# Performance work log

Hardware: AMD Instinct MI355X
Metric: run time of the kernel (lower is better)

The kernel has to match this reference:

```python
import math
import jax, jax.numpy as jnp
from jax import lax
import numpy as np

D_MODEL = 2048
BATCH = 4
SEQ = 4096
DEPTH = 2

CTX_LEN = 256
GRID_W = 64
NORM_EPS = 1e-6

HY_WIDTH = D_MODEL
HY_EMB = 33
HY_BANDS = (HY_EMB - 1) // 2
HY_FILTER_HIDDEN = 64
HY_FAST_DECAY_PCT = 0.3
HY_SLOW_DECAY_PCT = 1.5
HY_DECAY_TARGET = 1e-2

RET_HEADS = 8
RET_QK_DIM = D_MODEL // RET_HEADS
RET_V_DIM = 2 * D_MODEL // RET_HEADS
RET_QK_WIDTH = RET_HEADS * RET_QK_DIM
RET_V_WIDTH = RET_HEADS * RET_V_DIM
RET_CHUNK = 128
ROPE_BASE = 10000.0

SPLIT_SIZES = (RET_QK_WIDTH, RET_QK_WIDTH, RET_V_WIDTH, RET_V_WIDTH, 3 * HY_WIDTH, HY_WIDTH, 2 * D_MODEL)
IN_WIDTH = sum(SPLIT_SIZES)
ADA_WIDTH = 3 * D_MODEL


def rmsnorm(x, g):
    xf = x.astype(jnp.float32)
    y = xf * lax.rsqrt(jnp.mean(xf * xf, axis=-1, keepdims=True) + NORM_EPS)
    return (y * g.astype(jnp.float32)).astype(x.dtype)


def ada_modulation(cond, ada_w, ada_b):
    mod = jax.nn.silu(cond) @ ada_w + ada_b
    return jnp.split(mod, 3, axis=-1)


def short_conv(u, w, b):
    L = u.shape[1]
    up = jnp.pad(u, ((0, 0), (1, 1), (0, 0)))
    return up[:, 0:L] * w[0] + up[:, 1:L + 1] * w[1] + up[:, 2:L + 2] * w[2] + b


def hyena_filters(L, w1, b1, w2, b2, w3, b3, freq, w_out):
    t = jnp.linspace(0.0, 1.0, L, dtype=jnp.float32)[:, None]
    ang = 2.0 * math.pi * jnp.arange(L, dtype=jnp.float32)[:, None] / L
    f = jnp.linspace(1e-4, HY_BANDS - 1, HY_BANDS, dtype=jnp.float32)[None, :]
    z = jnp.concatenate([t, jnp.cos(f * ang), -jnp.sin(f * ang)], axis=-1).astype(w1.dtype)
    h = jnp.sin(freq * (z @ w1 + b1))
    h = jnp.sin(freq * (h @ w2 + b2))
    h = jnp.sin(freq * (h @ w3 + b3))
    h = (h @ w_out).astype(jnp.float32)
    max_decay = math.log(HY_DECAY_TARGET) / HY_FAST_DECAY_PCT
    min_decay = math.log(HY_DECAY_TARGET) / HY_SLOW_DECAY_PCT
    deltas = jnp.abs(jnp.linspace(min_decay, max_decay, HY_WIDTH, dtype=jnp.float32))
    window = jnp.exp(-t * deltas[None, :])
    return h[:, :HY_WIDTH] * window, h[:, HY_WIDTH:] * window


def fft_long_conv(u, hf, hb):
    L, C = hf.shape
    k = jnp.concatenate([hf, jnp.zeros((1, C), jnp.float32), hb[1:][::-1]], axis=0)
    kf = jnp.fft.rfft(k, n=2 * L, axis=0)
    uf = jnp.fft.rfft(u.astype(jnp.float32), n=2 * L, axis=1)
    y = jnp.fft.irfft(uf * kf[None], n=2 * L, axis=1)[:, :L]
    return y.astype(u.dtype)


def to_heads(u, d):
    B, L, _ = u.shape
    return u.reshape(B, L, RET_HEADS, d).transpose(0, 2, 1, 3).astype(jnp.float32)


def rotary_2d(u, row, col):
    dh = u.shape[-1]
    half, quarter = dh // 2, dh // 4
    inv = 1.0 / (ROPE_BASE ** (jnp.arange(quarter, dtype=jnp.float32) / quarter))

    def rot(part, pos):
        a = pos[:, None] * inv[None, :]
        cos, sin = jnp.cos(a), jnp.sin(a)
        p1, p2 = part[..., :quarter], part[..., quarter:]
        return jnp.concatenate([p1 * cos - p2 * sin, p1 * sin + p2 * cos], axis=-1)

    return jnp.concatenate([rot(u[..., :half], row), rot(u[..., half:], col)], axis=-1)


def retention_scan(q, k, v, log_gamma, s0):
    B, H, L, _ = q.shape
    dv = v.shape[-1]
    n = L // RET_CHUNK

    def chunks(u):
        return u.reshape(B, H, n, RET_CHUNK, u.shape[-1]).transpose(2, 0, 1, 3, 4)

    idx = jnp.arange(RET_CHUNK, dtype=jnp.float32)
    lg = log_gamma.astype(jnp.float32)[:, None]
    diff = idx[:, None] - idx[None, :]
    inner_decay = jnp.where(diff >= 0, jnp.exp(lg[:, :, None] * jnp.maximum(diff, 0.0)), 0.0)
    q_decay = jnp.exp(lg * (idx + 1.0))[:, :, None]
    k_decay = jnp.exp(lg * (RET_CHUNK - 1.0 - idx))[:, :, None]
    chunk_decay = jnp.exp(lg * RET_CHUNK)[:, :, None]

    def step(s, blk):
        qi, ki, vi = blk
        scores = jnp.einsum('bhqd,bhkd->bhqk', qi, ki) * inner_decay
        o = jnp.einsum('bhqk,bhkv->bhqv', scores, vi) + jnp.einsum('bhqd,bhdv->bhqv', qi * q_decay, s)
        s = s * chunk_decay + jnp.einsum('bhkd,bhkv->bhdv', ki * k_decay, vi)
        return s, o

    s, o = lax.scan(step, s0, (chunks(q), chunks(k), chunks(v)))
    return o.transpose(1, 2, 0, 3, 4).reshape(B, H, L, dv), s


def head_rmsnorm(o):
    return o * lax.rsqrt(jnp.mean(o * o, axis=-1, keepdims=True) + NORM_EPS)


def mixer(h, rope_pos, s0_f, s0_b, w_in, conv_w, conv_b, f_w1, f_b1, f_w2, f_b2, f_w3, f_b3,
          f_freq, f_wout, hy_bias, log_decay, w_hy_out, w_ret_out, w_o):
    B, L, _ = h.shape
    points = np.cumsum(SPLIT_SIZES)[:-1].tolist()
    q, k, v, ret_gate, hy_in, hy_gate, merge_gate = jnp.split(h @ w_in, points, axis=-1)

    hf, hb = hyena_filters(L, f_w1, f_b1, f_w2, f_b2, f_w3, f_b3, f_freq, f_wout)
    hv, hx0, hx1 = jnp.split(short_conv(hy_in, conv_w, conv_b), 3, axis=-1)
    hv = hv * hx1
    hv = fft_long_conv(hv, hf, hb) + hy_bias * hv
    hy_y = hv * hx0

    q = to_heads(q, RET_QK_DIM)
    k = to_heads(k, RET_QK_DIM) * (RET_QK_DIM ** -0.5)
    v = to_heads(v, RET_V_DIM)
    if rope_pos is not None:
        q = rotary_2d(q, rope_pos[0], rope_pos[1])
        k = rotary_2d(k, rope_pos[0], rope_pos[1])
    o_f, s_f = retention_scan(q, k, v, log_decay[0], s0_f)
    o_b, s_b = retention_scan(jnp.flip(q, 2), jnp.flip(k, 2), jnp.flip(v, 2), log_decay[1], s0_b)
    o = head_rmsnorm(o_f + jnp.flip(o_b, 2))
    ret_y = o.transpose(0, 2, 1, 3).reshape(B, L, RET_V_WIDTH).astype(h.dtype)

    g_hy, g_ret = jnp.split(merge_gate, 2, axis=-1)
    hy_out = (hy_y * jax.nn.silu(hy_gate)) @ w_hy_out
    ret_out = (ret_y * jax.nn.silu(ret_gate)) @ w_ret_out
    out = (jax.nn.sigmoid(g_hy) * hy_out + jax.nn.sigmoid(g_ret) * ret_out) @ w_o
    return out, s_f, s_b


def context_states(h_ctx, w_in, log_decay):
    kv = h_ctx @ w_in[:, RET_QK_WIDTH:2 * RET_QK_WIDTH + RET_V_WIDTH]
    k, v = jnp.split(kv, [RET_QK_WIDTH], axis=-1)
    k = to_heads(k, RET_QK_DIM) * (RET_QK_DIM ** -0.5)
    v = to_heads(v, RET_V_DIM)
    L = k.shape[2]
    pos = jnp.arange(L, dtype=jnp.float32)
    w_f = jnp.exp(log_decay[0][:, None] * (L - 1.0 - pos))
    w_b = jnp.exp(log_decay[1][:, None] * pos)
    s_f = jnp.einsum('bhld,hl,bhlv->bhdv', k, w_f, v)
    s_b = jnp.einsum('bhld,hl,bhlv->bhdv', k, w_b, v)
    return s_f, s_b


def setup_inputs(seed: int = 0) -> dict:
    key = jax.random.key(seed)
    ks = jax.random.split(key, 24)
    f32 = jnp.float32

    def nrm(k, shape, s):
        return jax.random.normal(k, shape, f32) * s

    base_decay = np.log(-np.log(1.0 - 2.0 ** (-5.0 - np.arange(RET_HEADS)))).astype(np.float32)
    return {
        "x": nrm(ks[0], (BATCH, SEQ, D_MODEL), 1.0),
        "c": nrm(ks[1], (BATCH, D_MODEL), 1.0),
        "ctx": nrm(ks[2], (BATCH, CTX_LEN, D_MODEL), 1.0),
        "c_ctx": nrm(ks[3], (D_MODEL,), 1.0),
        "ln_g": 1.0 + nrm(ks[4], (DEPTH, D_MODEL), 0.02),
        "ada_w": nrm(ks[5], (DEPTH, D_MODEL, ADA_WIDTH), 0.5 * D_MODEL ** -0.5),
        "ada_b": nrm(ks[6], (DEPTH, ADA_WIDTH), 0.02),
        "w_in": nrm(ks[7], (DEPTH, D_MODEL, IN_WIDTH), D_MODEL ** -0.5),
        "hy_conv_w": nrm(ks[8], (DEPTH, 3, 3 * HY_WIDTH), 3.0 ** -0.5),
        "hy_conv_b": nrm(ks[9], (DEPTH, 3 * HY_WIDTH), 0.02),
        "hy_filt_w1": nrm(ks[10], (DEPTH, HY_EMB, HY_FILTER_HIDDEN), HY_EMB ** -0.5),
        "hy_filt_b1": nrm(ks[11], (DEPTH, HY_FILTER_HIDDEN), 0.02),
        "hy_filt_w2": nrm(ks[12], (DEPTH, HY_FILTER_HIDDEN, HY_FILTER_HIDDEN), HY_FILTER_HIDDEN ** -0.5),
        "hy_filt_b2": nrm(ks[13], (DEPTH, HY_FILTER_HIDDEN), 0.02),
        "hy_filt_w3": nrm(ks[14], (DEPTH, HY_FILTER_HIDDEN, HY_FILTER_HIDDEN), HY_FILTER_HIDDEN ** -0.5),
        "hy_filt_b3": nrm(ks[15], (DEPTH, HY_FILTER_HIDDEN), 0.02),
        "hy_filt_freq": 1.0 + nrm(ks[16], (DEPTH, HY_FILTER_HIDDEN), 0.02),
        "hy_filt_wout": nrm(ks[17], (DEPTH, HY_FILTER_HIDDEN, 2 * HY_WIDTH), 0.2 * HY_FILTER_HIDDEN ** -0.5),
        "hy_bias": nrm(ks[18], (DEPTH, HY_WIDTH), 0.1),
        "ret_decay": jnp.asarray(base_decay)[None, None, :] + nrm(ks[19], (DEPTH, 2, RET_HEADS), 0.01),
        "w_hy_out": nrm(ks[20], (DEPTH, HY_WIDTH, D_MODEL), HY_WIDTH ** -0.5),
        "w_ret_out": nrm(ks[21], (DEPTH, RET_V_WIDTH, D_MODEL), RET_V_WIDTH ** -0.5),
        "w_o": nrm(ks[22], (DEPTH, D_MODEL, D_MODEL), D_MODEL ** -0.5),
        "final_g": 1.0 + nrm(ks[23], (D_MODEL,), 0.02),
    }


def reference(x, c, ctx, c_ctx, ln_g, ada_w, ada_b, w_in, hy_conv_w, hy_conv_b, hy_filt_w1,
              hy_filt_b1, hy_filt_w2, hy_filt_b2, hy_filt_w3, hy_filt_b3, hy_filt_freq,
              hy_filt_wout, hy_bias, ret_decay, w_hy_out, w_ret_out, w_o, final_g):
    B, L, _ = x.shape
    rows = L // GRID_W
    row = jnp.repeat(jnp.arange(rows, dtype=jnp.float32), GRID_W)
    col = jnp.tile(jnp.arange(GRID_W, dtype=jnp.float32), rows)
    zero_state = jnp.zeros((B, RET_HEADS, RET_QK_DIM, RET_V_DIM), jnp.float32)

    for i in range(DEPTH):
        log_decay = -jnp.exp(ret_decay[i].astype(jnp.float32))
        mixer_params = (w_in[i], hy_conv_w[i], hy_conv_b[i], hy_filt_w1[i], hy_filt_b1[i],
                        hy_filt_w2[i], hy_filt_b2[i], hy_filt_w3[i], hy_filt_b3[i],
                        hy_filt_freq[i], hy_filt_wout[i], hy_bias[i], log_decay,
                        w_hy_out[i], w_ret_out[i], w_o[i])

        sh_c, sc_c, g_c = ada_modulation(c_ctx[None, None, :], ada_w[i], ada_b[i])
        h_ctx = rmsnorm(ctx, ln_g[i]) * (1.0 + sc_c) + sh_c
        if i < DEPTH - 1:
            out_c, s_ctx_f, s_ctx_b = mixer(h_ctx, None, zero_state, zero_state, *mixer_params)
            ctx_next = ctx + g_c * out_c
        else:
            s_ctx_f, s_ctx_b = context_states(h_ctx, w_in[i], log_decay)
            ctx_next = ctx

        sh, sc, g = ada_modulation(c[:, None, :], ada_w[i], ada_b[i])
        h = rmsnorm(x, ln_g[i]) * (1.0 + sc) + sh
        out, _, _ = mixer(h, (row, col), s_ctx_f, s_ctx_b, *mixer_params)
        x = x + g * out
        ctx = ctx_next

    return rmsnorm(x, final_g)
```

## Files before the change

kernel.hip:

```cpp
#include <hip/hip_runtime.h>
#include <hip/hip_cooperative_groups.h>
#include <cstdio>
namespace cg = cooperative_groups;
#ifndef PROBE
#define PROBE 0
#endif

typedef unsigned short bf16_t;
typedef short bf16x8 __attribute__((ext_vector_type(8)));
typedef float f32x4 __attribute__((ext_vector_type(4)));
typedef float f32x16 __attribute__((ext_vector_type(16)));
typedef unsigned u32x4 __attribute__((ext_vector_type(4)));
typedef unsigned u32x2 __attribute__((ext_vector_type(2)));
#define DI __device__ __forceinline__

DI int otid(int wid) { int t; asm volatile("v_mbcnt_lo_u32_b32 %0, -1, 0\n\tv_mbcnt_hi_u32_b32 %0, -1, %0" : "=v"(t)); return wid * 64 + t; }
DI float wsum(float v, int lane) {
#pragma unroll
  for (int o = 32; o > 0; o >>= 1) v += __int_as_float(__builtin_amdgcn_ds_bpermute((lane ^ o) << 2, __float_as_int(v)));
  return v; }
DI float bf2f(bf16_t u) { return __uint_as_float(((unsigned)u) << 16); }
typedef __bf16 bf16v2 __attribute__((ext_vector_type(2)));
typedef float f32v2 __attribute__((ext_vector_type(2)));
DI unsigned pk2(float lo, float hi) { f32v2 v = {lo, hi}; bf16v2 b = __builtin_convertvector(v, bf16v2); return __builtin_bit_cast(unsigned, b); }
DI bf16_t f2bf(float f) { return (bf16_t)(pk2(f, 0.f) & 0xffffu); }
DI float lo2f(unsigned u) { return __uint_as_float(u << 16); }
DI float hi2f(unsigned u) { return __uint_as_float(u & 0xffff0000u); }
DI float sigmoidf_(float v) { return 1.f / (1.f + __expf(-v)); }
DI float siluf_(float v) { return v / (1.f + __expf(-v)); }

constexpr int DM = 2048, NB = 4, SEQ = 4096, CTXL = 256, NLAT = NB * SEQ, NCTX = NB * CTXL, MT = NLAT + NCTX;
constexpr int INW = 24576, NH = 8, DK = 256, DV = 512, TT = SEQ + CTXL;
constexpr int LOFF = 4128, GLEN = 8320;      constexpr size_t G_LAYER = ((size_t)2048 * 8320 * 2 + 255) & ~(size_t)255;
constexpr int USTR = 6560;

constexpr size_t AL(size_t x) { return (x + 255) & ~(size_t)255; }
constexpr size_t OFF_WTIN = 0;
constexpr size_t OFF_WTHY = OFF_WTIN + AL((size_t)INW * DM * 2);
constexpr size_t OFF_WTRET = OFF_WTHY + AL((size_t)DM * DM * 2);
constexpr size_t OFF_WTO = OFF_WTRET + AL((size_t)DM * 4096 * 2);
constexpr size_t OFF_G = OFF_WTO + AL((size_t)DM * DM * 2);
constexpr size_t OFF_GC = OFF_G + 2 * AL((size_t)DM * GLEN * 2);
constexpr size_t OFF_MOD = OFF_GC + AL((size_t)DM * 512 * 4);
constexpr size_t OFF_H = OFF_MOD + AL((size_t)2 * 5 * 6144 * 4);
constexpr size_t OFF_PQ = OFF_H + AL((size_t)MT * DM * 2);
constexpr size_t OFF_PK = OFF_PQ + AL((size_t)MT * DM * 2);
constexpr size_t OFF_PV = OFF_PK + AL((size_t)MT * DM * 2);
constexpr size_t OFF_PRG = OFF_PV + AL((size_t)MT * 4096 * 2);
constexpr size_t OFF_PHY = OFF_PRG + AL((size_t)MT * 4096 * 2);
constexpr size_t OFF_PHG = OFF_PHY + AL((size_t)MT * 6144 * 2);
constexpr size_t OFF_PMG = OFF_PHG + AL((size_t)MT * DM * 2);
constexpr size_t OFF_KT = OFF_PMG + AL((size_t)MT * 4096 * 2);
constexpr size_t OFF_VT = OFF_KT + AL((size_t)NB * NH * DK * TT * 2);
constexpr size_t OFF_UT = OFF_VT + AL((size_t)NB * NH * DV * TT * 2);
constexpr size_t OFF_UTC = OFF_UT + AL((size_t)DM * NB * SEQ * 2);
constexpr size_t OFF_HV = OFF_UTC + AL((size_t)DM * NB * CTXL * 2);
constexpr size_t OFF_HX0 = OFF_HV + AL((size_t)MT * DM * 2);
constexpr size_t OFF_CTXR = OFF_HX0 + AL((size_t)MT * DM * 2);
constexpr size_t WS_NEED = OFF_CTXR + AL((size_t)NCTX * DM * 4);
constexpr size_t OFF_OF = OFF_PV, OFF_OB = OFF_PHY, OFF_T1 = OFF_PHY + AL((size_t)MT * 4096 * 2);

struct Params {
  const float *x, *c, *ctx, *c_ctx, *ln_g, *ada_w, *ada_b, *w_in, *conv_w, *conv_b, *fw1, *fb1, *fw2, *fb2, *fw3, *fb3, *ffreq, *fwout, *hy_bias, *ret_decay, *w_hy_out, *w_ret_out, *w_o, *final_g;
  float* out;
  unsigned char* ws;
  int wid, pad_;
};

namespace pg8 {
#define PG8_LAS __attribute__((address_space(3)))
constexpr int BM = 256, BK = 64, HALF = 128, HTB = HALF * BK * 2, STAGE_BYTES = 8 * HTB, NXCD = 8, WGM = 8;
__host__ __device__ __forceinline__ int lds_byte(int r, int c) { const int st = (r >> 4) * 2 + (c >> 5), rr = r & 15, cc = c & 31, ob = rr * 64 + cc * 2; return st * 1024 + (ob ^ (((ob >> 9) & 1) << 5)); }
__host__ __device__ __forceinline__ void stage_rc(int b, int& R, int& C) { const int st = b / 1024, sb = b % 1024, swz = sb ^ (((sb >> 9) & 1) << 5); R = (st >> 1) * 16 + swz / 64; C = (st & 1) * 32 + (swz % 64) / 2; }
__host__ __device__ __forceinline__ int perm32(int rho) { const int n = rho >> 4, i = rho & 15; return 8 * (i >> 2) + 4 * n + (i & 3); }
struct Unit { int pm, pn; };
struct Gemm { const bf16_t* A; const bf16_t* Bt; int M, N, K, wid; };
struct Order {
    int nM, nN, nwg, G, c, nx_m, nx_n, x_pn0;
    __device__ void init(int nM_, int nN_, int G_, int c_, int nx_m_, int nx_n_, int x_pn0_) { nM = nM_; nN = nN_; nwg = nM * nN; G = G_; c = c_; nx_m = nx_m_; nx_n = nx_n_; x_pn0 = x_pn0_; }
    __device__ bool next(int i, Unit& u) const {
        const long L = (long)i * G + c;
        if (L >= nwg) { const int e = (int)(L - nwg); if (e >= nx_m * nx_n) return false; u.pm = nM + e % nx_m; u.pn = x_pn0 + e / nx_m; return true; }
        int wgid = (int)L; { const int q = nwg / NXCD, r = nwg % NXCD, xcd = wgid % NXCD, off = wgid / NXCD; wgid = (xcd < r ? xcd * (q + 1) : r * (q + 1) + (xcd - r) * q) + off; }
// ... 326 lines not shown
}
__device__ void phase_final(const Params& p) {
  const int lane = otid(p.wid) & 63, gw = blockIdx.x * 8 + (otid(p.wid) >> 6), nw = gridDim.x * 8;
  for (int r = gw; r < NLAT; r += nw) {
    float* src = p.out + (size_t)r * 2048; float4 v[8]; float ss = 0.f;
#pragma unroll
    for (int i = 0; i < 8; ++i) { v[i] = *(const float4*)(src + i * 256 + lane * 4); ss += v[i].x * v[i].x + v[i].y * v[i].y + v[i].z * v[i].z + v[i].w * v[i].w; }
    ss = wsum(ss, lane);
    const float rs = rsqrtf(ss * (1.f / 2048.f) + 1e-6f);
#pragma unroll
    for (int i = 0; i < 8; ++i) { const int col = i * 256 + lane * 4; const float4 g = *(const float4*)(p.final_g + col); float4 o; o.x = v[i].x * rs * g.x; o.y = v[i].y * rs * g.y; o.z = v[i].z * rs * g.z; o.w = v[i].w * rs * g.w; *(float4*)(src + col) = o; }
  }
}

DI void tok_tile(int tk, int& b, int& t0, bool& isctx) { if (tk < 256) { b = tk >> 6; t0 = (tk & 63) * 64; isctx = false; } else { b = (tk - 256) >> 2; t0 = ((tk - 256) & 3) * 64; isctx = true; } }
DI int tok_row(int b, int t, bool isctx) { return isctx ? NLAT + b * CTXL + t : b * SEQ + t; }

__device__ void phase_prep(const Params& p, int l, unsigned char* shm, int mask) {
  const int tid = otid(p.wid), lane = tid & 63;
  float2* cs = (float2*)shm;
  unsigned char* reg2 = shm + 32768;
  for (int i = tid; i < 4096; i += 512) { const int pos = i >> 6, j = i & 63; const float inv = 1.f / powf(10000.f, (float)j / 64.f); float s, c; sincosf((float)pos * inv, &s, &c); cs[i] = make_float2(c, s); }
  __syncthreads();
  if (mask & 1) { bf16_t* PQ = (bf16_t*)(p.ws + OFF_PQ); const int gw = blockIdx.x * 8 + (tid >> 6), nw = gridDim.x * 8;
#pragma unroll 2
    for (int r = gw; r < NLAT; r += nw) { const int t = r & 4095, rp = t >> 6, cp = t & 63; bf16_t* row = PQ + (size_t)r * 2048;
#pragma unroll
      for (int e = 0; e < 2; ++e) { const int cmb = lane + 64 * e, hh = cmb >> 4, hf = (cmb >> 3) & 1, j8 = (cmb & 7) * 8; bf16_t* q = row + hh * 256 + hf * 128 + j8;
        const u32x4 a = *(const u32x4*)q, bq = *(const u32x4*)(q + 64); const float2* cp2 = cs + (hf ? cp : rp) * 64 + j8; u32x4 oa, ob;
#pragma unroll
        for (int w = 0; w < 4; ++w) { const float2 v0 = cp2[2 * w], v1 = cp2[2 * w + 1]; const float p10 = lo2f(a[w]), p11 = hi2f(a[w]), p20 = lo2f(bq[w]), p21 = hi2f(bq[w]);
          oa[w] = pk2(p10 * v0.x - p20 * v0.y, p11 * v1.x - p21 * v1.y); ob[w] = pk2(p10 * v0.y + p20 * v0.x, p11 * v1.y + p21 * v1.x); }
        *(u32x4*)q = oa; *(u32x4*)(q + 64) = ob; } } }
  if (mask & 2) { unsigned* tl = (unsigned*)reg2;
    bf16_t* tls = (bf16_t*)reg2;
    u32x4 pre[4];
#define PB_DECODE(it_) const int tk = (it_) / 24, sub = (it_) % 24; int b, t0; bool isctx; tok_tile(tk, b, t0, isctx); \
      bf16_t* src; int ld, co; bf16_t* dst; const bool isk = sub < 8; \
      if (isk) { src = (bf16_t*)(p.ws + OFF_PK); ld = 2048; co = sub * 256; dst = (bf16_t*)(p.ws + OFF_KT) + (size_t)((b * 8 + sub) * 256) * TT; } \
      else { const int hh = (sub - 8) >> 1, hf = (sub - 8) & 1; src = (bf16_t*)(p.ws + OFF_PV); ld = 4096; co = hh * 512 + hf * 256; dst = (bf16_t*)(p.ws + OFF_VT) + (size_t)((b * 8 + hh) * 512 + hf * 256) * TT; } \
      const int row0 = tok_row(b, t0, isctx), tt0 = isctx ? t0 : CTXL + t0;
#define PB_LOAD(it_) do { PB_DECODE(it_) (void)dst; (void)tt0; _Pragma("unroll") for (int e = 0; e < 4; ++e) { const int id = tid + 512 * e, row = id >> 5, pc = id & 31; pre[e] = *(const u32x4*)(src + (size_t)(row0 + row) * ld + co + pc * 8); } } while (0)
    const int nit = 272 * 24;
    if ((int)blockIdx.x < nit) PB_LOAD((int)blockIdx.x);
    for (int it = blockIdx.x; it < nit; it += gridDim.x) {
      PB_DECODE(it)
#pragma unroll
      for (int e = 0; e < 4; ++e) { const int id = tid + 512 * e, row = id >> 5, pc = id & 31; unsigned* d = tl + row * 129 + pc * 4; d[0] = pre[e][0]; d[1] = pre[e][1]; d[2] = pre[e][2]; d[3] = pre[e][3]; }
      if (it + (int)gridDim.x < nit) PB_LOAD(it + (int)gridDim.x);
      __syncthreads();
      if (isk && !isctx) {
#pragma unroll 4
        for (int e = 0; e < 16; ++e) { const int id = tid + 512 * e, tok = id >> 7, pr = id & 127, hf = pr >> 6, j = pr & 63; const int t = t0 + tok;
          const float2 v = cs[(hf ? (t & 63) : (t >> 6)) * 64 + j]; bf16_t* q = tls + tok * 258 + hf * 128 + j;
          const float p1 = bf2f(q[0]), p2 = bf2f(q[64]); q[0] = f2bf(p1 * v.x - p2 * v.y); q[64] = f2bf(p1 * v.y + p2 * v.x); }
        __syncthreads();
#pragma unroll
        for (int e = 0; e < 4; ++e) { const int id = tid + 512 * e, row = id >> 5, pc = id & 31; const unsigned* d = tl + row * 129 + pc * 4; u32x4 v; v[0] = d[0]; v[1] = d[1]; v[2] = d[2]; v[3] = d[3];
          *(u32x4*)(src + (size_t)(row0 + row) * ld + co + pc * 8) = v; }
      }
      { const int d2 = tid & 127, tg = (tid >> 7) * 16; unsigned w[16];
#pragma unroll
        for (int e = 0; e < 16; ++e) w[e] = tl[(tg + e) * 129 + d2];
#pragma unroll
        for (int q = 0; q < 2; ++q) { u32x4 o0, o1;
#pragma unroll
          for (int e = 0; e < 4; ++e) { const unsigned x = w[q * 8 + 2 * e], y = w[q * 8 + 2 * e + 1]; o0[e] = (x & 0xffffu) | (y << 16); o1[e] = (x >> 16) | (y & 0xffff0000u); }
          *(u32x4*)(dst + (size_t)(2 * d2) * TT + tt0 + tg + q * 8) = o0; *(u32x4*)(dst + (size_t)(2 * d2 + 1) * TT + tt0 + tg + q * 8) = o1; } }
      __syncthreads();
    }
#undef PB_DECODE
#undef PB_LOAD
  }
  if (mask & 4) { float* in = (float*)reg2;
    bf16_t* ut = (bf16_t*)(reg2 + 3 * 66 * 64 * 4);
    const bf16_t* PHY = (const bf16_t*)(p.ws + OFF_PHY); bf16_t* HV = (bf16_t*)(p.ws + OFF_HV); bf16_t* HX0 = (bf16_t*)(p.ws + OFF_HX0);
    const float* cw = p.conv_w + (size_t)l * 3 * 6144; const float* cb = p.conv_b + (size_t)l * 6144;
    const int nit = ((l == 0) ? 272 : 256) * 32;
    u32x4 pre[4];
#define PC_DECODE(it_) const int tk = (it_) >> 5, c0 = ((it_) & 31) * 64; int b, t0; bool isctx; tok_tile(tk, b, t0, isctx); const int Ls = isctx ? CTXL : SEQ; const int row0 = tok_row(b, t0, isctx);
#define PC_LOAD(it_) do { PC_DECODE(it_) _Pragma("unroll") for (int e = 0; e < 4; ++e) { const int id = tid + 512 * e; const int pi = id / 528, rem = id % 528, rr = rem >> 3, pc = rem & 7; const int t = t0 - 1 + rr; \
        u32x4 v; v[0] = 0u; v[1] = 0u; v[2] = 0u; v[3] = 0u; if (id < 1584 && t >= 0 && t < Ls) v = *(const u32x4*)(PHY + (size_t)(row0 - 1 + rr) * 6144 + pi * 2048 + c0 + pc * 8); pre[e] = v; } } while (0)
    if ((int)blockIdx.x < nit) PC_LOAD((int)blockIdx.x);
    for (int it = blockIdx.x; it < nit; it += gridDim.x) {
      PC_DECODE(it) (void)Ls;
#pragma unroll
      for (int e = 0; e < 4; ++e) { const int id = tid + 512 * e; if (id < 1584) { const int pi = id / 528, rem = id % 528, rr = rem >> 3, pc = rem & 7; const u32x4 v = pre[e];
        float* d = in + (pi * 66 + rr) * 64 + pc * 8;
        *(float4*)d = make_float4(lo2f(v[0]), hi2f(v[0]), lo2f(v[1]), hi2f(v[1])); *(float4*)(d + 4) = make_float4(lo2f(v[2]), hi2f(v[2]), lo2f(v[3]), hi2f(v[3])); } }
      if (it + (int)gridDim.x < nit) PC_LOAD(it + (int)gridDim.x);
      __syncthreads();
      { const int cg8 = (tid & 7) * 8, tok = tid >> 3;
        float cv[3][8];
#pragma unroll
        for (int pi = 0; pi < 3; ++pi) { const float* wp = cw + pi * 2048 + c0 + cg8;
          const float4 ba = *(const float4*)(cb + pi * 2048 + c0 + cg8), bb = *(const float4*)(cb + pi * 2048 + c0 + cg8 + 4);
// ... 119 lines not shown
      for (int u = 0; u < 8; ++u) {
        CONV_LDFRAG(W[u], it * 8 + u);
        const bf16x8 bf = *(const bf16x8*)(Ub + 136 * it + 16 * u);
#pragma unroll
        for (int h = 0; h < 4; ++h) acc[h] = __builtin_amdgcn_mfma_f32_32x32x16_bf16(W[(u - 2 * h) & 7], bf, acc[h], 0, 0, 0);
      }
    }
    { bf16_t* yrow = UT + ((size_t)(pr * 2 + ch) * 4 + b) * SEQ + 128 * (8 * q + a_l) + 4 * g;
#pragma unroll
      for (int h = 0; h < 4; ++h)
#pragma unroll
        for (int rq = 0; rq < 4; ++rq) { u32x2 o; o[0] = pk2(acc[h][4 * rq], acc[h][4 * rq + 1]); o[1] = pk2(acc[h][4 * rq + 2], acc[h][4 * rq + 3]); *(u32x2*)(yrow + 32 * h + 8 * rq) = o; } }
    __syncthreads();
  }
#undef CONV_LDFRAG
}

template <int KD> DI f32x16 mma_tile(f32x16 acc, const bf16_t* A, int lda, const bf16_t* B, int ldb, int lane) {
  const int r = lane & 31, g8 = (lane >> 5) * 8; const bf16_t* ap = A + r * lda + g8; const bf16_t* bp = B + r * ldb + g8;
#pragma unroll 4
  for (int k0 = 0; k0 < KD; k0 += 16) acc = __builtin_amdgcn_mfma_f32_32x32x16_bf16(*(const bf16x8*)(ap + k0), *(const bf16x8*)(bp + k0), acc, 0, 0, 0);
  return acc;
}
__device__ void phase_ret(const Params& p, int l, unsigned char* shm) {
  constexpr int QS = 264, TS = 72;
  const int tid = otid(p.wid), lane = tid & 63, wid = tid >> 6, g = lane >> 5;
  bf16_t* Qs = (bf16_t*)shm; bf16_t* Ks = Qs + 64 * QS; bf16_t* Kts = Ks + 64 * QS; bf16_t* Vts = Kts + 256 * TS; bf16_t* Ps = Vts + 64 * TS; bf16_t* Sts = Ps + 64 * TS;
  const bf16_t* PQ = (const bf16_t*)(p.ws + OFF_PQ); const bf16_t* PK = (const bf16_t*)(p.ws + OFF_PK);
  const bf16_t* KT = (const bf16_t*)(p.ws + OFF_KT); const bf16_t* VT = (const bf16_t*)(p.ws + OFF_VT);
  for (int it0 = blockIdx.x; it0 < 512; it0 += gridDim.x) {
    int it = it0;
    if (gridDim.x == 256) { const int xcd = it0 & 7, idx = (it0 >> 3) & 31, r = it0 >> 8; it = ((xcd + 8 * ((idx >> 3) + 4 * r)) << 3) | (idx & 7); }
    const int sl = it & 7, dir = (it >> 3) & 1, h = (it >> 4) & 7, b = it >> 7;
    const float lg = -expf(p.ret_decay[(l * 2 + dir) * 8 + h]);
    bf16_t* O = (bf16_t*)(p.ws + (dir ? OFF_OB : OFF_OF));
    for (int i = tid; i < 64 * QS / 2; i += 512) ((unsigned*)Sts)[i] = 0u;
    f32x16 S[4], cross;
#pragma unroll
    for (int x = 0; x < 4; ++x)
#pragma unroll
      for (int e = 0; e < 16; ++e) S[x][e] = 0.f;
#pragma unroll
    for (int e = 0; e < 16; ++e) cross[e] = 0.f;
    const float cd = __expf(lg * 64.f);
    const int tid2 = otid(p.wid), ln2 = tid2 & 63, g2 = ln2 >> 5;
    const int pc8 = tid2 & 7;
    float dk[8], mk[16];
#pragma unroll
    for (int w = 0; w < 8; ++w) { const int tok = pc8 * 8 + w; dk[w] = __expf(lg * (float)(dir ? tok : 63 - tok)); }
    const int wq = (tid2 >> 6) & 3, t_hi = wq >> 1, t_lo = wq & 1;
    { const int i = t_lo * 32 + (ln2 & 31);
#pragma unroll
      for (int e = 0; e < 16; ++e) { const int j = t_hi * 32 + (e & 3) + 8 * (e >> 2) + 4 * g2; const int diff = dir ? (j - i) : (i - j); mk[e] = diff >= 0 ? __expf(lg * (float)(dir ? -i : i - 63)) : 0.f; } }
    const int qi = t_hi * 32 + (ln2 & 31);
    const float qd = __expf(lg * (float)(dir ? 64 - qi : qi + 1));
    u32x4 rq[4], rk[4], rt[4], rv;
    const unsigned qo_l = (unsigned)(tid >> 5) * 2048u + (unsigned)(h * 256 + (tid & 31) * 8);
    const unsigned ko_l = (unsigned)((b * 8 + h) * 256 + (tid >> 3)) * (unsigned)TT + (unsigned)(pc8 * 8);
    const unsigned vo_l = (unsigned)((b * 8 + h) * 512 + sl * 64 + (tid >> 3)) * (unsigned)TT + (unsigned)(pc8 * 8);
#define RET_CHUNK(step_, isctx_, t0_) do { if ((step_) < 4) { isctx_ = true; t0_ = (dir ? 3 - (step_) : (step_)) * 64; } else { isctx_ = false; const int cn_ = (step_) - 4; t0_ = (dir ? 63 - cn_ : cn_) * 64; } } while (0)
#define RET_LOAD(step_) do { bool ic_; int t0n_; RET_CHUNK(step_, ic_, t0n_); const unsigned r0_ = (unsigned)tok_row(b, t0n_, ic_) * 2048u + qo_l; const unsigned tt_ = (unsigned)(ic_ ? t0n_ : CTXL + t0n_); \
      _Pragma("unroll") for (int e = 0; e < 4; ++e) { rq[e] = *(const u32x4*)(PQ + (r0_ + (unsigned)e * 32768u)); rk[e] = *(const u32x4*)(PK + (r0_ + (unsigned)e * 32768u)); rt[e] = *(const u32x4*)(KT + (ko_l + tt_ + (unsigned)e * (unsigned)(64 * TT))); } \
      rv = *(const u32x4*)(VT + (vo_l + tt_)); } while (0)
    RET_LOAD(0);
#pragma unroll 1
    for (int step = 0; step < 68; ++step) {
      bool isctx; int t0; RET_CHUNK(step, isctx, t0);
      const int row0 = tok_row(b, t0, isctx);
      __syncthreads();
#pragma unroll
      for (int e = 0; e < 4; ++e) { const int row = (tid >> 5) + 16 * e, pc = tid & 31;
        *(u32x4*)(Qs + row * QS + pc * 8) = rq[e]; *(u32x4*)(Ks + row * QS + pc * 8) = rk[e];
        *(u32x4*)(Kts + ((tid >> 3) + 64 * e) * TS + pc8 * 8) = rt[e]; }
      { u32x4 o;
#pragma unroll
        for (int w = 0; w < 4; ++w) o[w] = pk2(lo2f(rv[w]) * dk[2 * w], hi2f(rv[w]) * dk[2 * w + 1]);
        *(u32x4*)(Vts + (tid >> 3) * TS + pc8 * 8) = o; }
      if (step + 1 < 68) RET_LOAD(step + 1);
      __syncthreads();
      if (wid < 4) {
        f32x16 sc;
#pragma unroll
        for (int e = 0; e < 16; ++e) sc[e] = 0.f;
        sc = mma_tile<256>(sc, Ks + t_hi * 32 * QS, QS, Qs + t_lo * 32 * QS, QS, lane);
        const int i = t_lo * 32 + (lane & 31);
#pragma unroll
        for (int r4 = 0; r4 < 4; ++r4) { u32x2 o; o[0] = pk2(sc[4 * r4] * mk[4 * r4], sc[4 * r4 + 1] * mk[4 * r4 + 1]); o[1] = pk2(sc[4 * r4 + 2] * mk[4 * r4 + 2], sc[4 * r4 + 3] * mk[4 * r4 + 3]);
          *(u32x2*)(Ps + i * TS + t_hi * 32 + 8 * r4 + 4 * g) = o; }
      } else {
#pragma unroll
        for (int e = 0; e < 16; ++e) cross[e] = 0.f;
        cross = mma_tile<256>(cross, Sts + t_lo * 32 * QS, QS, Qs + t_hi * 32 * QS, QS, lane);
      }
      __syncthreads();
      if (wid < 4) {
#pragma unroll
        for (int x = 0; x < 4; ++x) { const int td = 2 * wid + (x >> 1), tc = x & 1;
#pragma unroll
          for (int e = 0; e < 16; ++e) S[x][e] *= cd;
          S[x] = mma_tile<64>(S[x], Kts + td * 32 * TS, TS, Vts + tc * 32 * TS, TS, lane);
          const int c = tc * 32 + (lane & 31);
#pragma unroll
          for (int r4 = 0; r4 < 4; ++r4) { u32x2 o; o[0] = pk2(S[x][4 * r4], S[x][4 * r4 + 1]); o[1] = pk2(S[x][4 * r4 + 2], S[x][4 * r4 + 3]); *(u32x2*)(Sts + c * QS + td * 32 + 8 * r4 + 4 * g) = o; } }
      } else {
        f32x16 in_;
#pragma unroll
        for (int e = 0; e < 16; ++e) in_[e] = 0.f;
        in_ = mma_tile<64>(in_, Vts + t_lo * 32 * TS, TS, Ps + t_hi * 32 * TS, TS, lane);
        const unsigned ob = (unsigned)(row0 + qi) * 4096u + (unsigned)(h * 512 + sl * 64 + t_lo * 32 + 4 * g);
#pragma unroll
        for (int r4 = 0; r4 < 4; ++r4) { u32x2 o; o[0] = pk2(in_[4 * r4] + qd * cross[4 * r4], in_[4 * r4 + 1] + qd * cross[4 * r4 + 1]); o[1] = pk2(in_[4 * r4 + 2] + qd * cross[4 * r4 + 2], in_[4 * r4 + 3] + qd * cross[4 * r4 + 3]);
          *(u32x2*)(O + (ob + (unsigned)(8 * r4))) = o; }
      }
    }
    __syncthreads();
  }
#undef RET_CHUNK
#undef RET_LOAD
}

__global__ void __launch_bounds__(512, 2) mega(Params p_in) {
  Params p = p_in; p.wid = __builtin_amdgcn_readfirstlane((int)(threadIdx.x >> 6));
  extern __shared__ __attribute__((aligned(16))) unsigned char shm[];
  cg::grid_group grid = cg::this_grid();
  PG8_LAS unsigned char* lds = (PG8_LAS unsigned char*)shm;
  const bf16_t* H = (const bf16_t*)(p.ws + OFF_H);
#pragma unroll 1
  for (int rep = 0; rep < (PROBE == 1 ? 2 : 1); ++rep) { phase_filters(p, shm); phase_mod(p, shm); }
  grid.sync();
  for (int l = 0; l < 2; ++l) {
#pragma unroll 1
    for (int rep = 0; rep < (PROBE == 1 ? 2 : 1); ++rep) { phase_cvt(p, l, shm); phase_norm(p, l); }
    grid.sync();
    { pg8::Gemm g; g.wid = p.wid; g.A = H; g.Bt = (const bf16_t*)(p.ws + OFF_WTIN); g.M = MT; g.N = INW; g.K = DM;
      pg8::Order S; S.init(64, 96, (int)gridDim.x, (int)blockIdx.x, 4, l == 0 ? 96 : 24, l == 0 ? 0 : 8);
      EpiG1 E; E.ws = p.ws; pg8::gemm_phase<EpiG1, pg8::Order>(lds, g, S, E); }
    grid.sync();
#pragma unroll 1
    for (int rep = 0; rep < (PROBE == 2 ? 2 : 1); ++rep) phase_prep(p, l, shm, rep ? 4 : 7);
    grid.sync();
    phase_conv(p, l, shm); phase_ret(p, l, shm);
    grid.sync();
#pragma unroll 1
    for (int rep = 0; rep < (PROBE == 2 ? 2 : 1); ++rep) phase_post(p, l, shm, rep ? 3 : 7);
    grid.sync();
    { const int nM = (l == 0) ? 68 : 64;
      pg8::Order S; S.init(nM, 8, (int)gridDim.x, (int)blockIdx.x, 0, 0, 0);
      { pg8::Gemm g; g.wid = p.wid; g.A = H; g.Bt = (const bf16_t*)(p.ws + OFF_WTHY); g.M = nM * 256; g.N = DM; g.K = DM; EpiG23<0> E; E.ws = p.ws; pg8::gemm_phase<EpiG23<0>, pg8::Order>(lds, g, S, E); }
      { pg8::Gemm g; g.wid = p.wid; g.A = (const bf16_t*)(p.ws + OFF_OF); g.Bt = (const bf16_t*)(p.ws + OFF_WTRET); g.M = nM * 256; g.N = DM; g.K = 4096; EpiG23<1> E; E.ws = p.ws; pg8::gemm_phase<EpiG23<1>, pg8::Order>(lds, g, S, E); }
      grid.sync();
      { pg8::Gemm g; g.wid = p.wid; g.A = (const bf16_t*)(p.ws + OFF_T1); g.Bt = (const bf16_t*)(p.ws + OFF_WTO); g.M = nM * 256; g.N = DM; g.K = DM;
        EpiG4 E; E.xin = (l == 0) ? p.x : p.out; E.cin = p.ctx; E.xout = p.out; E.cout = (float*)(p.ws + OFF_CTXR); E.mod = (const float*)(p.ws + OFF_MOD) + (size_t)l * 5 * 6144;
        pg8::gemm_phase<EpiG4, pg8::Order>(lds, g, S, E); } }
    grid.sync();
  }
  phase_final(p);
}

extern "C" void kernel_launch(void* const* d_in, const int* in_sizes, int n_in, void* d_out, int out_size, void* d_ws, size_t ws_size, hipStream_t stream) {
  constexpr size_t kDynLds = 157696;
  static int grid_blocks = 0;
  if (!grid_blocks) {
    hipFuncSetAttribute((const void*)mega, hipFuncAttributeMaxDynamicSharedMemorySize, (int)kDynLds);
    int dev = 0, cus = 0, per_cu = 0;
    hipGetDevice(&dev);
    hipDeviceGetAttribute(&cus, hipDeviceAttributeMultiprocessorCount, dev);
    hipOccupancyMaxActiveBlocksPerMultiprocessor(&per_cu, (const void*)mega, 512, kDynLds);
    grid_blocks = cus * (per_cu >= 1 ? 1 : 0);
    if (ws_size < WS_NEED || grid_blocks <= 0) { fprintf(stderr, "workspace %zu < %zu or no occupancy (%d)\n", ws_size, (size_t)WS_NEED, per_cu); grid_blocks = grid_blocks > 0 ? grid_blocks : 256; }
  }
  Params p{};
  p.x = (const float*)d_in[0]; p.c = (const float*)d_in[1]; p.ctx = (const float*)d_in[2]; p.c_ctx = (const float*)d_in[3]; p.ln_g = (const float*)d_in[4];
  p.ada_w = (const float*)d_in[5]; p.ada_b = (const float*)d_in[6]; p.w_in = (const float*)d_in[7]; p.conv_w = (const float*)d_in[8]; p.conv_b = (const float*)d_in[9];
  p.fw1 = (const float*)d_in[10]; p.fb1 = (const float*)d_in[11]; p.fw2 = (const float*)d_in[12]; p.fb2 = (const float*)d_in[13]; p.fw3 = (const float*)d_in[14]; p.fb3 = (const float*)d_in[15];
  p.ffreq = (const float*)d_in[16]; p.fwout = (const float*)d_in[17]; p.hy_bias = (const float*)d_in[18]; p.ret_decay = (const float*)d_in[19];
  p.w_hy_out = (const float*)d_in[20]; p.w_ret_out = (const float*)d_in[21]; p.w_o = (const float*)d_in[22]; p.final_g = (const float*)d_in[23];
  p.out = (float*)d_out; p.ws = (unsigned char*)d_ws;
  void* args[] = {&p};
  hipError_t e = hipLaunchCooperativeKernel((void*)mega, dim3(grid_blocks), dim3(512), args, kDynLds, stream);
  if (e != hipSuccess) fprintf(stderr, "cooperative launch failed: %s (grid %d)\n", hipGetErrorString(e), grid_blocks);
}
```

Measured before the change: 8.066 ms.

## Drop K/V transpose pass; read row-major K/V via LDS transpose reads in retention

Removes the prep phase that transposed K and V into KT/VT buffers (and applied RoPE to K there). RoPE for K now runs alongside Q in the row-wise rotation loop. The retention phase loads row-major K and V directly and builds the transposed MFMA operands with ds_read_tr16_b64 LDS transpose reads. Each work item now covers a 128-wide V slice (256 items instead of 512), and all 8 waves share the cross, intra and state-update work. This trades a global-memory transpose pass for more LDS traffic and per-item work, and slightly increases dynamic LDS.

```diff
diff --git a/kernel.hip b/kernel.hip
--- a/kernel.hip
+++ b/kernel.hip
@@ -12,6 +12,7 @@
 typedef float f32x16 __attribute__((ext_vector_type(16)));
 typedef unsigned u32x4 __attribute__((ext_vector_type(4)));
 typedef unsigned u32x2 __attribute__((ext_vector_type(2)));
+typedef short s16x4 __attribute__((ext_vector_type(4)));
 #define DI __device__ __forceinline__
 
 DI int otid(int wid) { int t; asm volatile("v_mbcnt_lo_u32_b32 %0, -1, 0\n\tv_mbcnt_hi_u32_b32 %0, -1, %0" : "=v"(t)); return wid * 64 + t; }
@@ -58,7 +59,7 @@
 constexpr size_t OFF_HX0 = OFF_HV + AL((size_t)MT * DM * 2);
 constexpr size_t OFF_CTXR = OFF_HX0 + AL((size_t)MT * DM * 2);
 constexpr size_t WS_NEED = OFF_CTXR + AL((size_t)NCTX * DM * 4);
-constexpr size_t OFF_OF = OFF_PV, OFF_OB = OFF_PHY, OFF_T1 = OFF_PHY + AL((size_t)MT * 4096 * 2);
+constexpr size_t OFF_OF = OFF_KT, OFF_OB = OFF_PHY, OFF_T1 = OFF_PHY + AL((size_t)MT * 4096 * 2);
 
 struct Params {
   const float *x, *c, *ctx, *c_ctx, *ln_g, *ada_w, *ada_b, *w_in, *conv_w, *conv_b, *fw1, *fb1, *fw2, *fb2, *fw3, *fb3, *ffreq, *fwout, *hy_bias, *ret_decay, *w_hy_out, *w_ret_out, *w_o, *final_g;
@@ -431,9 +432,10 @@
   unsigned char* reg2 = shm + 32768;
   for (int i = tid; i < 4096; i += 512) { const int pos = i >> 6, j = i & 63; const float inv = 1.f / powf(10000.f, (float)j / 64.f); float s, c; sincosf((float)pos * inv, &s, &c); cs[i] = make_float2(c, s); }
   __syncthreads();
-  if (mask & 1) { bf16_t* PQ = (bf16_t*)(p.ws + OFF_PQ); const int gw = blockIdx.x * 8 + (tid >> 6), nw = gridDim.x * 8;
-#pragma unroll 2
-    for (int r = gw; r < NLAT; r += nw) { const int t = r & 4095, rp = t >> 6, cp = t & 63; bf16_t* row = PQ + (size_t)r * 2048;
+  if (mask & 1) { const int gw = blockIdx.x * 8 + (tid >> 6), nw = gridDim.x * 8;
+#pragma unroll 1
+    for (int r = gw; r < 2 * NLAT; r += nw) { const int rr = r >> 1; const int t = rr & 4095, rp = t >> 6, cp = t & 63;
+      bf16_t* row = (bf16_t*)(p.ws + ((r & 1) ? OFF_PK : OFF_PQ)) + (size_t)rr * 2048;
 #pragma unroll
       for (int e = 0; e < 2; ++e) { const int cmb = lane + 64 * e, hh = cmb >> 4, hf = (cmb >> 3) & 1, j8 = (cmb & 7) * 8; bf16_t* q = row + hh * 256 + hf * 128 + j8;
         const u32x4 a = *(const u32x4*)q, bq = *(const u32x4*)(q + 64); const float2* cp2 = cs + (hf ? cp : rp) * 64 + j8; u32x4 oa, ob;
@@ -441,46 +443,6 @@
         for (int w = 0; w < 4; ++w) { const float2 v0 = cp2[2 * w], v1 = cp2[2 * w + 1]; const float p10 = lo2f(a[w]), p11 = hi2f(a[w]), p20 = lo2f(bq[w]), p21 = hi2f(bq[w]);
           oa[w] = pk2(p10 * v0.x - p20 * v0.y, p11 * v1.x - p21 * v1.y); ob[w] = pk2(p10 * v0.y + p20 * v0.x, p11 * v1.y + p21 * v1.x); }
         *(u32x4*)q = oa; *(u32x4*)(q + 64) = ob; } } }
-  if (mask & 2) { unsigned* tl = (unsigned*)reg2;
-    bf16_t* tls = (bf16_t*)reg2;
-    u32x4 pre[4];
-#define PB_DECODE(it_) const int tk = (it_) / 24, sub = (it_) % 24; int b, t0; bool isctx; tok_tile(tk, b, t0, isctx); \
-      bf16_t* src; int ld, co; bf16_t* dst; const bool isk = sub < 8; \
-      if (isk) { src = (bf16_t*)(p.ws + OFF_PK); ld = 2048; co = sub * 256; dst = (bf16_t*)(p.ws + OFF_KT) + (size_t)((b * 8 + sub) * 256) * TT; } \
-      else { const int hh = (sub - 8) >> 1, hf = (sub - 8) & 1; src = (bf16_t*)(p.ws + OFF_PV); ld = 4096; co = hh * 512 + hf * 256; dst = (bf16_t*)(p.ws + OFF_VT) + (size_t)((b * 8 + hh) * 512 + hf * 256) * TT; } \
-      const int row0 = tok_row(b, t0, isctx), tt0 = isctx ? t0 : CTXL + t0;
-#define PB_LOAD(it_) do { PB_DECODE(it_) (void)dst; (void)tt0; _Pragma("unroll") for (int e = 0; e < 4; ++e) { const int id = tid + 512 * e, row = id >> 5, pc = id & 31; pre[e] = *(const u32x4*)(src + (size_t)(row0 + row) * ld + co + pc * 8); } } while (0)
-    const int nit = 272 * 24;
-    if ((int)blockIdx.x < nit) PB_LOAD((int)blockIdx.x);
-    for (int it = blockIdx.x; it < nit; it += gridDim.x) {
-      PB_DECODE(it)
-#pragma unroll
-      for (int e = 0; e < 4; ++e) { const int id = tid + 512 * e, row = id >> 5, pc = id & 31; unsigned* d = tl + row * 129 + pc * 4; d[0] = pre[e][0]; d[1] = pre[e][1]; d[2] = pre[e][2]; d[3] = pre[e][3]; }
-      if (it + (int)gridDim.x < nit) PB_LOAD(it + (int)gridDim.x);
-      __syncthreads();
-      if (isk && !isctx) {
-#pragma unroll 4
-        for (int e = 0; e < 16; ++e) { const int id = tid + 512 * e, tok = id >> 7, pr = id & 127, hf = pr >> 6, j = pr & 63; const int t = t0 + tok;
-          const float2 v = cs[(hf ? (t & 63) : (t >> 6)) * 64 + j]; bf16_t* q = tls + tok * 258 + hf * 128 + j;
-          const float p1 = bf2f(q[0]), p2 = bf2f(q[64]); q[0] = f2bf(p1 * v.x - p2 * v.y); q[64] = f2bf(p1 * v.y + p2 * v.x); }
-        __syncthreads();
-#pragma unroll
-        for (int e = 0; e < 4; ++e) { const int id = tid + 512 * e, row = id >> 5, pc = id & 31; const unsigned* d = tl + row * 129 + pc * 4; u32x4 v; v[0] = d[0]; v[1] = d[1]; v[2] = d[2]; v[3] = d[3];
-          *(u32x4*)(src + (size_t)(row0 + row) * ld + co + pc * 8) = v; }
-      }
-      { const int d2 = tid & 127, tg = (tid >> 7) * 16; unsigned w[16];
-#pragma unroll
-        for (int e = 0; e < 16; ++e) w[e] = tl[(tg + e) * 129 + d2];
-#pragma unroll
-        for (int q = 0; q < 2; ++q) { u32x4 o0, o1;
-#pragma unroll
-          for (int e = 0; e < 4; ++e) { const unsigned x = w[q * 8 + 2 * e], y = w[q * 8 + 2 * e + 1]; o0[e] = (x & 0xffffu) | (y << 16); o1[e] = (x >> 16) | (y & 0xffff0000u); }
-          *(u32x4*)(dst + (size_t)(2 * d2) * TT + tt0 + tg + q * 8) = o0; *(u32x4*)(dst + (size_t)(2 * d2 + 1) * TT + tt0 + tg + q * 8) = o1; } }
-      __syncthreads();
-    }
-#undef PB_DECODE
-#undef PB_LOAD
-  }
   if (mask & 4) { float* in = (float*)reg2;
     bf16_t* ut = (bf16_t*)(reg2 + 3 * 66 * 64 * 4);
     const bf16_t* PHY = (const bf16_t*)(p.ws + OFF_PHY); bf16_t* HV = (bf16_t*)(p.ws + OFF_HV); bf16_t* HX0 = (bf16_t*)(p.ws + OFF_HX0);
@@ -646,19 +608,25 @@
   for (int k0 = 0; k0 < KD; k0 += 16) acc = __builtin_amdgcn_mfma_f32_32x32x16_bf16(*(const bf16x8*)(ap + k0), *(const bf16x8*)(bp + k0), acc, 0, 0, 0);
   return acc;
 }
+DI bf16x8 tr_frag(const bf16_t* img, int ld, int lane) {
+  const int h = lane >> 5, blk = (lane >> 4) & 1, q = (lane & 15) >> 2, pp = lane & 3;
+  const bf16_t* a = img + (8 * h + q) * ld + 16 * blk + 4 * pp;
+  const s16x4 r0 = __builtin_amdgcn_ds_read_tr16_b64_v4i16((__attribute__((address_space(3))) s16x4*)a);
+  const s16x4 r1 = __builtin_amdgcn_ds_read_tr16_b64_v4i16((__attribute__((address_space(3))) s16x4*)(a + 4 * ld));
+  bf16x8 f; f[0] = r0[0]; f[1] = r0[1]; f[2] = r0[2]; f[3] = r0[3]; f[4] = r1[0]; f[5] = r1[1]; f[6] = r1[2]; f[7] = r1[3]; return f;
+}
 __device__ void phase_ret(const Params& p, int l, unsigned char* shm) {
-  constexpr int QS = 264, TS = 72;
+  constexpr int QS = 264, VS = 144, TS = 72;
   const int tid = otid(p.wid), lane = tid & 63, wid = tid >> 6, g = lane >> 5;
-  bf16_t* Qs = (bf16_t*)shm; bf16_t* Ks = Qs + 64 * QS; bf16_t* Kts = Ks + 64 * QS; bf16_t* Vts = Kts + 256 * TS; bf16_t* Ps = Vts + 64 * TS; bf16_t* Sts = Ps + 64 * TS;
-  const bf16_t* PQ = (const bf16_t*)(p.ws + OFF_PQ); const bf16_t* PK = (const bf16_t*)(p.ws + OFF_PK);
-  const bf16_t* KT = (const bf16_t*)(p.ws + OFF_KT); const bf16_t* VT = (const bf16_t*)(p.ws + OFF_VT);
-  for (int it0 = blockIdx.x; it0 < 512; it0 += gridDim.x) {
+  bf16_t* Qs = (bf16_t*)shm; bf16_t* Ks = Qs + 64 * QS; bf16_t* Vs = Ks + 64 * QS; bf16_t* Ps = Vs + 64 * VS; bf16_t* Sts = Ps + 64 * TS;
+  const bf16_t* PQ = (const bf16_t*)(p.ws + OFF_PQ); const bf16_t* PK = (const bf16_t*)(p.ws + OFF_PK); const bf16_t* PV = (const bf16_t*)(p.ws + OFF_PV);
+  for (int it0 = blockIdx.x; it0 < 256; it0 += gridDim.x) {
     int it = it0;
-    if (gridDim.x == 256) { const int xcd = it0 & 7, idx = (it0 >> 3) & 31, r = it0 >> 8; it = ((xcd + 8 * ((idx >> 3) + 4 * r)) << 3) | (idx & 7); }
-    const int sl = it & 7, dir = (it >> 3) & 1, h = (it >> 4) & 7, b = it >> 7;
+    if (gridDim.x == 256) { const int xcd = it0 & 7, idx = it0 >> 3; it = ((xcd + 8 * (idx >> 2)) << 2) | (idx & 3); }
+    const int sl = it & 3, dir = (it >> 2) & 1, h = (it >> 3) & 7, b = it >> 6;
     const float lg = -expf(p.ret_decay[(l * 2 + dir) * 8 + h]);
     bf16_t* O = (bf16_t*)(p.ws + (dir ? OFF_OB : OFF_OF));
-    for (int i = tid; i < 64 * QS / 2; i += 512) ((unsigned*)Sts)[i] = 0u;
+    for (int i = tid; i < 128 * QS / 2; i += 512) ((unsigned*)Sts)[i] = 0u;
     f32x16 S[4], cross;
 #pragma unroll
     for (int x = 0; x < 4; ++x)
@@ -667,25 +635,24 @@
 #pragma unroll
     for (int e = 0; e < 16; ++e) cross[e] = 0.f;
     const float cd = __expf(lg * 64.f);
-    const int tid2 = otid(p.wid), ln2 = tid2 & 63, g2 = ln2 >> 5;
-    const int pc8 = tid2 & 7;
-    float dk[8], mk[16];
-#pragma unroll
-    for (int w = 0; w < 8; ++w) { const int tok = pc8 * 8 + w; dk[w] = __expf(lg * (float)(dir ? tok : 63 - tok)); }
-    const int wq = (tid2 >> 6) & 3, t_hi = wq >> 1, t_lo = wq & 1;
-    { const int i = t_lo * 32 + (ln2 & 31);
-#pragma unroll
-      for (int e = 0; e < 16; ++e) { const int j = t_hi * 32 + (e & 3) + 8 * (e >> 2) + 4 * g2; const int diff = dir ? (j - i) : (i - j); mk[e] = diff >= 0 ? __expf(lg * (float)(dir ? -i : i - 63)) : 0.f; } }
-    const int qi = t_hi * 32 + (ln2 & 31);
+    const int tid2 = otid(p.wid), ln2 = tid2 & 63, g2 = ln2 >> 5, w2 = tid2 >> 6;
+    float mk[16], dkv[2];
+#pragma unroll
+    for (int e = 0; e < 2; ++e) { const int tok = (tid2 >> 4) + 32 * e; dkv[e] = __expf(lg * (float)(dir ? tok : 63 - tok)); }
+    const int wq = w2 & 3, s_tj = wq >> 1, s_ti = wq & 1;
+    const int o_tc = w2 >> 1, o_ti = w2 & 1;
+    { const int i = s_ti * 32 + (ln2 & 31);
+#pragma unroll
+      for (int e = 0; e < 16; ++e) { const int j = s_tj * 32 + (e & 3) + 8 * (e >> 2) + 4 * g2; const int diff = dir ? (j - i) : (i - j); mk[e] = diff >= 0 ? __expf(lg * (float)(dir ? -i : i - 63)) : 0.f; } }
+    const int qi = o_ti * 32 + (ln2 & 31);
     const float qd = __expf(lg * (float)(dir ? 64 - qi : qi + 1));
-    u32x4 rq[4], rk[4], rt[4], rv;
+    u32x4 rq[4], rk[4], rv[2];
     const unsigned qo_l = (unsigned)(tid >> 5) * 2048u + (unsigned)(h * 256 + (tid & 31) * 8);
-    const unsigned ko_l = (unsigned)((b * 8 + h) * 256 + (tid >> 3)) * (unsigned)TT + (unsigned)(pc8 * 8);
-    const unsigned vo_l = (unsigned)((b * 8 + h) * 512 + sl * 64 + (tid >> 3)) * (unsigned)TT + (unsigned)(pc8 * 8);
+    const unsigned vo_l = (unsigned)(tid >> 4) * 4096u + (unsigned)(h * 512 + sl * 128 + (tid & 15) * 8);
 #define RET_CHUNK(step_, isctx_, t0_) do { if ((step_) < 4) { isctx_ = true; t0_ = (dir ? 3 - (step_) : (step_)) * 64; } else { isctx_ = false; const int cn_ = (step_) - 4; t0_ = (dir ? 63 - cn_ : cn_) * 64; } } while (0)
-#define RET_LOAD(step_) do { bool ic_; int t0n_; RET_CHUNK(step_, ic_, t0n_); const unsigned r0_ = (unsigned)tok_row(b, t0n_, ic_) * 2048u + qo_l; const unsigned tt_ = (unsigned)(ic_ ? t0n_ : CTXL + t0n_); \
-      _Pragma("unroll") for (int e = 0; e < 4; ++e) { rq[e] = *(const u32x4*)(PQ + (r0_ + (unsigned)e * 32768u)); rk[e] = *(const u32x4*)(PK + (r0_ + (unsigned)e * 32768u)); rt[e] = *(const u32x4*)(KT + (ko_l + tt_ + (unsigned)e * (unsigned)(64 * TT))); } \
-      rv = *(const u32x4*)(VT + (vo_l + tt_)); } while (0)
+#define RET_LOAD(step_) do { bool ic_; int t0n_; RET_CHUNK(step_, ic_, t0n_); const unsigned rw_ = (unsigned)tok_row(b, t0n_, ic_); \
+      _Pragma("unroll") for (int e = 0; e < 4; ++e) { rq[e] = *(const u32x4*)(PQ + (rw_ * 2048u + qo_l + (unsigned)e * 32768u)); rk[e] = *(const u32x4*)(PK + (rw_ * 2048u + qo_l + (unsigned)e * 32768u)); } \
+      _Pragma("unroll") for (int e = 0; e < 2; ++e) rv[e] = *(const u32x4*)(PV + (rw_ * 4096u + vo_l + (unsigned)e * 131072u)); } while (0)
     RET_LOAD(0);
 #pragma unroll 1
     for (int step = 0; step < 68; ++step) {
@@ -693,49 +660,50 @@
       const int row0 = tok_row(b, t0, isctx);
       __syncthreads();
 #pragma unroll
-      for (int e = 0; e < 4; ++e) { const int row = (tid >> 5) + 16 * e, pc = tid & 31;
-        *(u32x4*)(Qs + row * QS + pc * 8) = rq[e]; *(u32x4*)(Ks + row * QS + pc * 8) = rk[e];
-        *(u32x4*)(Kts + ((tid >> 3) + 64 * e) * TS + pc8 * 8) = rt[e]; }
-      { u32x4 o;
-#pragma unroll
-        for (int w = 0; w < 4; ++w) o[w] = pk2(lo2f(rv[w]) * dk[2 * w], hi2f(rv[w]) * dk[2 * w + 1]);
-        *(u32x4*)(Vts + (tid >> 3) * TS + pc8 * 8) = o; }
+      for (int e = 0; e < 4; ++e) { const int row = (tid >> 5) + 16 * e, pc = tid & 31; *(u32x4*)(Qs + row * QS + pc * 8) = rq[e]; *(u32x4*)(Ks + row * QS + pc * 8) = rk[e]; }
+#pragma unroll
+      for (int e = 0; e < 2; ++e) { u32x4 o;
+#pragma unroll
+        for (int w = 0; w < 4; ++w) o[w] = pk2(lo2f(rv[e][w]) * dkv[e], hi2f(rv[e][w]) * dkv[e]);
+        *(u32x4*)(Vs + ((tid >> 4) + 32 * e) * VS + (tid & 15) * 8) = o; }
       if (step + 1 < 68) RET_LOAD(step + 1);
       __syncthreads();
       if (wid < 4) {
         f32x16 sc;
 #pragma unroll
         for (int e = 0; e < 16; ++e) sc[e] = 0.f;
-        sc = mma_tile<256>(sc, Ks + t_hi * 32 * QS, QS, Qs + t_lo * 32 * QS, QS, lane);
-        const int i = t_lo * 32 + (lane & 31);
+        sc = mma_tile<256>(sc, Ks + s_tj * 32 * QS, QS, Qs + s_ti * 32 * QS, QS, lane);
+        const int i = s_ti * 32 + (lane & 31);
 #pragma unroll
         for (int r4 = 0; r4 < 4; ++r4) { u32x2 o; o[0] = pk2(sc[4 * r4] * mk[4 * r4], sc[4 * r4 + 1] * mk[4 * r4 + 1]); o[1] = pk2(sc[4 * r4 + 2] * mk[4 * r4 + 2], sc[4 * r4 + 3] * mk[4 * r4 + 3]);
-          *(u32x2*)(Ps + i * TS + t_hi * 32 + 8 * r4 + 4 * g) = o; }
-      } else {
-#pragma unroll
-        for (int e = 0; e < 16; ++e) cross[e] = 0.f;
-        cross = mma_tile<256>(cross, Sts + t_lo * 32 * QS, QS, Qs + t_hi * 32 * QS, QS, lane);
+          *(u32x2*)(Ps + i * TS + s_tj * 32 + 8 * r4 + 4 * g) = o; }
       }
-      __syncthreads();
-      if (wid < 4) {
-#pragma unroll
-        for (int x = 0; x < 4; ++x) { const int td = 2 * wid + (x >> 1), tc = x & 1;
+#pragma unroll
+      for (int e = 0; e < 16; ++e) cross[e] = 0.f;
+      cross = mma_tile<256>(cross, Sts + o_tc * 32 * QS, QS, Qs + o_ti * 32 * QS, QS, lane);
+      __syncthreads();
+      { f32x16 in_;
+#pragma unroll
+        for (int e = 0; e < 16; ++e) in_[e] = 0.f;
+        const bf16_t* pb = Ps + (o_ti * 32 + (lane & 31)) * TS + 8 * g;
+#pragma unroll
+        for (int ks = 0; ks < 4; ++ks) in_ = __builtin_amdgcn_mfma_f32_32x32x16_bf16(tr_frag(Vs + 16 * ks * VS + 32 * o_tc, VS, lane), *(const bf16x8*)(pb + 16 * ks), in_, 0, 0, 0);
+        const unsigned ob = (unsigned)(row0 + qi) * 4096u + (unsigned)(h * 512 + sl * 128 + o_tc * 32 + 4 * g);
+#pragma unroll
+        for (int r4 = 0; r4 < 4; ++r4) { u32x2 o; o[0] = pk2(in_[4 * r4] + qd * cross[4 * r4], in_[4 * r4 + 1] + qd * cross[4 * r4 + 1]); o[1] = pk2(in_[4 * r4 + 2] + qd * cross[4 * r4 + 2], in_[4 * r4 + 3] + qd * cross[4 * r4 + 3]);
+          *(u32x2*)(O + (ob + (unsigned)(8 * r4))) = o; } }
+      { bf16x8 ka[4];
+#pragma unroll
+        for (int ks = 0; ks < 4; ++ks) ka[ks] = tr_frag(Ks + 16 * ks * QS + 32 * wid, QS, lane);
+#pragma unroll
+        for (int x = 0; x < 4; ++x) {
 #pragma unroll
           for (int e = 0; e < 16; ++e) S[x][e] *= cd;
-          S[x] = mma_tile<64>(S[x], Kts + td * 32 * TS, TS, Vts + tc * 32 * TS, TS, lane);
-          const int c = tc * 32 + (lane & 31);
-#pragma unroll
-          for (int r4 = 0; r4 < 4; ++r4) { u32x2 o; o[0] = pk2(S[x][4 * r4], S[x][4 * r4 + 1]); o[1] = pk2(S[x][4 * r4 + 2], S[x][4 * r4 + 3]); *(u32x2*)(Sts + c * QS + td * 32 + 8 * r4 + 4 * g) = o; } }
-      } else {
-        f32x16 in_;
-#pragma unroll
-        for (int e = 0; e < 16; ++e) in_[e] = 0.f;
-        in_ = mma_tile<64>(in_, Vts + t_lo * 32 * TS, TS, Ps + t_hi * 32 * TS, TS, lane);
-        const unsigned ob = (unsigned)(row0 + qi) * 4096u + (unsigned)(h * 512 + sl * 64 + t_lo * 32 + 4 * g);
-#pragma unroll
-        for (int r4 = 0; r4 < 4; ++r4) { u32x2 o; o[0] = pk2(in_[4 * r4] + qd * cross[4 * r4], in_[4 * r4 + 1] + qd * cross[4 * r4 + 1]); o[1] = pk2(in_[4 * r4 + 2] + qd * cross[4 * r4 + 2], in_[4 * r4 + 3] + qd * cross[4 * r4 + 3]);
-          *(u32x2*)(O + (ob + (unsigned)(8 * r4))) = o; }
-      }
+#pragma unroll
+          for (int ks = 0; ks < 4; ++ks) S[x] = __builtin_amdgcn_mfma_f32_32x32x16_bf16(ka[ks], tr_frag(Vs + 16 * ks * VS + 32 * x, VS, lane), S[x], 0, 0, 0);
+          const int c = x * 32 + (lane & 31);
+#pragma unroll
+          for (int r4 = 0; r4 < 4; ++r4) { u32x2 o; o[0] = pk2(S[x][4 * r4], S[x][4 * r4 + 1]); o[1] = pk2(S[x][4 * r4 + 2], S[x][4 * r4 + 3]); *(u32x2*)(Sts + c * QS + wid * 32 + 8 * r4 + 4 * g) = o; } } }
     }
     __syncthreads();
   }
@@ -782,7 +750,7 @@
 }
 
 extern "C" void kernel_launch(void* const* d_in, const int* in_sizes, int n_in, void* d_out, int out_size, void* d_ws, size_t ws_size, hipStream_t stream) {
-  constexpr size_t kDynLds = 157696;
+  constexpr size_t kDynLds = 162816;
   static int grid_blocks = 0;
   if (!grid_blocks) {
     hipFuncSetAttribute((const void*)mega, hipFuncAttributeMaxDynamicSharedMemorySize, (int)kDynLds);
```

Result: faster. 7.611 ms (-5.6%).
